# Optimization experiments

Measured on AMD Instinct MI355X. Metric: run time of the kernel, lower is better.

Reference implementation:

```python
import jax, jax.numpy as jnp
from jax import lax

D_MODEL = 1024
BATCH = 8
SEQ = 2048
DEPTH = 2

CTX_LEN = 256
GRID_W = 64
N_MOD = 9
D_FF = 2816
EPS = 1e-6
A_HEADS = 4
A_HEAD_DIM = 128
A_WIDTH = A_HEADS * A_HEAD_DIM
MLSTM_CHUNK = 128
CONV_W = 3
B_GROUPS = 4
B_GROUP_DIM = 128
B_WIDTH = B_GROUPS * B_GROUP_DIM
SGU_CHUNK = 128
EVEN_IN = 4 * A_WIDTH + 4 * A_HEADS + 2 * B_WIDTH
EVEN_MIX = A_WIDTH + B_WIDTH
C_HEADS = 16
C_KV_HEADS = 4
C_GROUP = C_HEADS // C_KV_HEADS
C_HEAD_DIM = 64
WINDOW = 128
ATTN_BLOCK = 128
ODD_QKV = (C_HEADS + 2 * C_KV_HEADS) * C_HEAD_DIM
ROPE_BASE = 10000.0
N_EVEN = (DEPTH + 1) // 2
N_ODD = DEPTH // 2


f32 = jnp.float32


def _rms_norm(t):
    tf = t.astype(f32)
    return (tf * lax.rsqrt(jnp.mean(tf * tf, axis=-1, keepdims=True) + EPS)).astype(t.dtype)


def _modulation(s, w, b):
    m = s @ w + b
    return m.reshape(s.shape[0], N_MOD, 1, D_MODEL)


def _modulate(h, shift, scale):
    return _rms_norm(h) * (1.0 + scale) + shift


def _swiglu(h, w_in, w_out):
    g, u = jnp.split(h @ w_in, 2, axis=-1)
    return (jax.nn.silu(g) * u) @ w_out


def _axial_rope_tables(T):
    rows = T // GRID_W
    row, col = jnp.meshgrid(jnp.arange(rows), jnp.arange(GRID_W), indexing='ij')
    n_freq = C_HEAD_DIM // 4
    inv = ROPE_BASE ** (-jnp.arange(n_freq, dtype=f32) / n_freq)
    ang = jnp.concatenate([row.reshape(-1, 1).astype(f32) * inv,
                           col.reshape(-1, 1).astype(f32) * inv], axis=-1)
    return jnp.cos(ang), jnp.sin(ang)


def _apply_rope(t, cos, sin):
    x1, x2 = t[..., 0::2], t[..., 1::2]
    cs = cos[None, :, None, :].astype(t.dtype)
    sn = sin[None, :, None, :].astype(t.dtype)
    return jnp.stack([x1 * cs - x2 * sn, x1 * sn + x2 * cs], axis=-1).reshape(t.shape)


def _centred_depthwise_conv(x, w):
    C = x.shape[-1]
    return lax.conv_general_dilated(x, w[:, None, :].astype(x.dtype), window_strides=(1,),
                                    padding=[(CONV_W // 2, CONV_W // 2)],
                                    dimension_numbers=('NWC', 'WIO', 'NWC'),
                                    feature_group_count=C)


def _zero_state(B_):
    return (jnp.zeros((B_, A_HEADS, A_HEAD_DIM, A_HEAD_DIM), f32),
            jnp.zeros((B_, A_HEADS, A_HEAD_DIM), f32),
            jnp.zeros((B_, A_HEADS), f32))


def _mlstm_chunkwise(q, k, v, ig, lf, state):
    B_, H, T, d = q.shape
    L = MLSTM_CHUNK
    N = T // L
    q = q.reshape(B_, H, N, L, d)
    k = k.reshape(B_, H, N, L, d)
    v = v.reshape(B_, H, N, L, d)
    ig = ig.reshape(B_, H, N, L)
    b = jnp.cumsum(lf.reshape(B_, H, N, L), axis=-1)
    g = b[..., -1]
    a = g[..., None] - b + ig
    m_loc = jnp.max(a, axis=-1)
    w = jnp.exp(a - m_loc[..., None])
    C_loc = jnp.einsum('bhnl,bhnld,bhnle->bhnde', w, k, v)
    n_loc = jnp.einsum('bhnl,bhnld->bhnd', w, k)

    def step(carry, xs):
        C, n, m = carry
        g_j, m_loc_j, C_loc_j, n_loc_j = xs
        m_new = jnp.maximum(g_j + m, m_loc_j)
        dec = jnp.exp(g_j + m - m_new)
        add = jnp.exp(m_loc_j - m_new)
        C_new = dec[..., None, None] * C + add[..., None, None] * C_loc_j
        n_new = dec[..., None] * n + add[..., None] * n_loc_j
        return (C_new, n_new, m_new), (C, n, m)

    xs = (jnp.moveaxis(g, 2, 0), jnp.moveaxis(m_loc, 2, 0),
          jnp.moveaxis(C_loc, 2, 0), jnp.moveaxis(n_loc, 2, 0))
    final, (C_prev, n_prev, m_prev) = lax.scan(step, state, xs)
    C_prev = jnp.moveaxis(C_prev, 0, 2)
    n_prev = jnp.moveaxis(n_prev, 0, 2)
    m_prev = jnp.moveaxis(m_prev, 0, 2)

    e = b + m_prev[..., None]
    tril = jnp.tril(jnp.ones((L, L), dtype=bool))
    Dm = jnp.where(tril, b[..., :, None] - b[..., None, :] + ig[..., None, :], -jnp.inf)
    m_t = jnp.maximum(e, jnp.max(Dm, axis=-1))
    S = jnp.einsum('bhntd,bhnsd->bhnts', q, k) * jnp.exp(Dm - m_t[..., None])
    inter = jnp.exp(e - m_t)
    num = (jnp.einsum('bhnts,bhnse->bhnte', S, v)
           + inter[..., None] * jnp.einsum('bhntd,bhnde->bhnte', q, C_prev))
    den = jnp.sum(S, axis=-1) + inter * jnp.einsum('bhntd,bhnd->bhnt', q, n_prev)
    h = num / jnp.maximum(jnp.abs(den), jnp.exp(-m_t))[..., None]
    return h.reshape(B_, H, T, d), final


def _flip(ts):
    return tuple(jnp.flip(t, axis=2) for t in ts)


def _even_stream_inputs(n, w_in, conv_w, gate_b):
    B_, T, _ = n.shape
    p = n @ w_in
    qk, v, o, gates, uv = jnp.split(
        p, [2 * A_WIDTH, 3 * A_WIDTH, 4 * A_WIDTH, 4 * A_WIDTH + 4 * A_HEADS], axis=-1)
    q, k = jnp.split(jax.nn.silu(_centred_depthwise_conv(qk, conv_w)), 2, axis=-1)

    def heads(t):
        return t.reshape(B_, T, A_HEADS, A_HEAD_DIM).transpose(0, 2, 1, 3).astype(f32)

    q, k, v = heads(q), heads(k) * (A_HEAD_DIM ** -0.5), heads(v)
    gt = (gates.astype(f32) + gate_b.reshape(-1).astype(f32)).reshape(B_, T, 4, A_HEADS).transpose(2, 0, 3, 1)
    fwd = (gt[0], jax.nn.log_sigmoid(gt[1]))
    bwd = (gt[2], jax.nn.log_sigmoid(gt[3]))
    return (q, k, v), fwd, bwd, o, uv


def _spatial_gating(uv, norm_g, ws, sb):
    u, v = jnp.split(jax.nn.gelu(uv), 2, axis=-1)
    v = _rms_norm(v) * norm_g
    B_, T, _ = v.shape
    vb = v.reshape(B_, T // SGU_CHUNK, SGU_CHUNK, B_GROUPS, B_GROUP_DIM)
    mixed = jnp.einsum('gpq,bnqgc->bnpgc', ws, vb) + sb.T[:, :, None]
    return u * mixed.reshape(B_, T, B_WIDTH)


def _even_output(hsum, o, uv, mnorm, sgu_g, ws, sb, w_out):
    B_, H, T, d = hsum.shape
    hn = hsum * lax.rsqrt(jnp.mean(hsum * hsum, axis=-1, keepdims=True) + EPS) * mnorm[None, :, None, :].astype(f32)
    h_a = jax.nn.sigmoid(o) * hn.transpose(0, 2, 1, 3).reshape(B_, T, A_WIDTH).astype(o.dtype)
    h_b = _spatial_gating(uv, sgu_g, ws, sb)
    return jnp.concatenate([h_a, h_b], axis=-1) @ w_out


def _even_mixer(nx, nc, w_in, w_out, conv_w, gate_b, mnorm, sgu_g, ws, sb, need_ctx):
    qkv_c, fw_c, bw_c, o_c, uv_c = _even_stream_inputs(nc, w_in, conv_w, gate_b)
    qkv_x, fw_x, bw_x, o_x, uv_x = _even_stream_inputs(nx, w_in, conv_w, gate_b)
    zero = _zero_state(nx.shape[0])
    hc_f, st_f = _mlstm_chunkwise(*qkv_c, *fw_c, zero)
    hc_b, st_b = _mlstm_chunkwise(*_flip(qkv_c), *_flip(bw_c), zero)
    hx_f, _ = _mlstm_chunkwise(*qkv_x, *fw_x, st_f)
    hx_b, _ = _mlstm_chunkwise(*_flip(qkv_x), *_flip(bw_x), st_b)
    yx = _even_output(hx_f + jnp.flip(hx_b, axis=2), o_x, uv_x, mnorm, sgu_g, ws, sb, w_out)
    yc = None
    if need_ctx:
        yc = _even_output(hc_f + jnp.flip(hc_b, axis=2), o_c, uv_c, mnorm, sgu_g, ws, sb, w_out)
    return yx, yc


def _softmax_with_sink(sink, *scores):
    ref = scores[0]
    s0 = jnp.broadcast_to(sink[None, :, :, None, None].astype(f32), ref.shape[:-1] + (1,))
    p = jax.nn.softmax(jnp.concatenate([s0] + [s.astype(f32) for s in scores], axis=-1), axis=-1)
    parts = []
    off = 1
    for s in scores:
        parts.append(p[..., off:off + s.shape[-1]])
        off += s.shape[-1]
    return parts


def _window_attention(q, k, v, kc, vc, sink):
    B_, T, _, _ = q.shape
    nb = T // ATTN_BLOCK
    scale = C_HEAD_DIM ** -0.5
    qb = (q * scale).reshape(B_, nb, ATTN_BLOCK, C_KV_HEADS, C_GROUP, C_HEAD_DIM).transpose(1, 0, 2, 3, 4, 5)
    pad = ((0, 0), (ATTN_BLOCK, ATTN_BLOCK), (0, 0), (0, 0))
    kp, vp = jnp.pad(k, pad), jnp.pad(v, pad)
    offs = jnp.arange(ATTN_BLOCK)
    band_offs = jnp.arange(3 * ATTN_BLOCK) - ATTN_BLOCK

    def block(args):
        qj, j = args
        start = j * ATTN_BLOCK
        kj = lax.dynamic_slice_in_dim(kp, start, 3 * ATTN_BLOCK, axis=1)
        vj = lax.dynamic_slice_in_dim(vp, start, 3 * ATTN_BLOCK, axis=1)
        qpos = start + offs
        kpos = start + band_offs
        valid = (jnp.abs(qpos[:, None] - kpos[None, :]) <= WINDOW) & (kpos[None, :] >= 0) & (kpos[None, :] < T)
        s_band = jnp.where(valid, jnp.einsum('bqhgd,bkhd->bhgqk', qj, kj).astype(f32), -jnp.inf)
        s_ctx = jnp.einsum('bqhgd,bkhd->bhgqk', qj, kc)
        p_ctx, p_band = _softmax_with_sink(sink, s_ctx, s_band)
        return (jnp.einsum('bhgqk,bkhd->bqhgd', p_ctx.astype(vc.dtype), vc)
                + jnp.einsum('bhgqk,bkhd->bqhgd', p_band.astype(vj.dtype), vj))

    out = lax.map(block, (qb, jnp.arange(nb)))
    return out.transpose(1, 0, 2, 3, 4, 5).reshape(B_, T, C_HEADS * C_HEAD_DIM)


def _context_attention(qc, kc, vc, sink):
    B_, Tc = qc.shape[:2]
    q = (qc * (C_HEAD_DIM ** -0.5)).reshape(B_, Tc, C_KV_HEADS, C_GROUP, C_HEAD_DIM)
    (p,) = _softmax_with_sink(sink, jnp.einsum('bqhgd,bkhd->bhgqk', q, kc))
    return jnp.einsum('bhgqk,bkhd->bqhgd', p.astype(vc.dtype), vc).reshape(B_, Tc, C_HEADS * C_HEAD_DIM)


def _odd_mixer(nx, nc, w_qkv, w_out, sink, cos, sin, need_ctx):
    B_, T, _ = nx.shape
    Tc = nc.shape[1]
    qdim = C_HEADS * C_HEAD_DIM
    kvdim = C_KV_HEADS * C_HEAD_DIM
    q, k, v = jnp.split(nx @ w_qkv, [qdim, qdim + kvdim], axis=-1)
    q = _apply_rope(q.reshape(B_, T, C_HEADS, C_HEAD_DIM), cos, sin)
    k = _apply_rope(k.reshape(B_, T, C_KV_HEADS, C_HEAD_DIM), cos, sin)
    v = v.reshape(B_, T, C_KV_HEADS, C_HEAD_DIM)
    kc, vc = jnp.split(nc @ w_qkv[:, qdim:], 2, axis=-1)
    kc = kc.reshape(B_, Tc, C_KV_HEADS, C_HEAD_DIM)
    vc = vc.reshape(B_, Tc, C_KV_HEADS, C_HEAD_DIM)
    sink = sink.reshape(C_KV_HEADS, C_GROUP)
    yx = _window_attention(q, k, v, kc, vc, sink) @ w_out
    yc = None
    if need_ctx:
        qc = (nc @ w_qkv[:, :qdim]).reshape(B_, Tc, C_HEADS, C_HEAD_DIM)
        yc = _context_attention(qc, kc, vc, sink) @ w_out
    return yx, yc


def setup_inputs(seed: int = 0) -> dict:
    key = jax.random.key(seed)
    ks = jax.random.split(key, 20)
    D = D_MODEL

    def nrm(k, shape, scale):
        return jax.random.normal(k, shape, jnp.float32) * scale
# ... rest of the reference not shown
```

## Files before the change

kernel.hip:

```cpp
#include <hip/hip_runtime.h>
#include <hip/hip_cooperative_groups.h>
#include <cstdio>
#include <cstdint>
namespace cg = cooperative_groups;
namespace pg8 {
#define PG8_LAS __attribute__((address_space(3)))
typedef unsigned short bf16_t;
typedef short bf16x8 __attribute__((ext_vector_type(8)));
typedef float f32x4 __attribute__((ext_vector_type(4)));
typedef unsigned u32x4 __attribute__((ext_vector_type(4)));
constexpr int BM = 256, BK = 64, HALF = 128, HTB = HALF * BK * 2  , STAGE_BYTES = 8 * HTB, NXCD = 8, WGM = 8;

__host__ __device__ __forceinline__ int lds_byte(int r, int c) { const int st = (r >> 4) * 2 + (c >> 5), rr = r & 15, cc = c & 31, ob = rr * 64 + cc * 2; return st * 1024 + (ob ^ (((ob >> 9) & 1) << 5)); }
__host__ __device__ __forceinline__ void stage_rc(int b, int& R, int& C) { const int st = b / 1024, sb = b % 1024, swz = sb ^ (((sb >> 9) & 1) << 5); R = (st >> 1) * 16 + swz / 64; C = (st & 1) * 32 + (swz % 64) / 2; }
__host__ __device__ __forceinline__ int perm32(int rho) { const int n = rho >> 4, i = rho & 15; return 8 * (i >> 2) + 4 * n + (i & 3); }

struct Unit { int pm, pn, k0, nt; };
struct Gemm { const bf16_t* A; const bf16_t* Bt; int M, N, K; };

struct StaticOrder {
    int nM, nN, nwg, G, c, ntf;
    __host__ __device__ void init(int M, int N, int G_, int c_, int K_) { nM = M / BM; nN = N / BM; nwg = nM * nN; G = G_; c = c_; ntf = K_ / BK; }
    __host__ __device__ __forceinline__ bool next(int i, Unit& u) const {
        const long L = (long)i * G + c; if (L >= nwg) return false;
// ... 201 lines not shown
__device__ __forceinline__ kargp kargs() { kargp p = (kargp)__builtin_amdgcn_kernarg_segment_ptr(); asm volatile("" : "+s"(p)); return p; }
#define KA(f) (kargs()->f)
typedef __bf16 bf16x2_t __attribute__((ext_vector_type(2)));
__device__ __forceinline__ unsigned pk2(float lo, float hi) { f32x2 v = {lo, hi}; bf16x2_t b = __builtin_convertvector(v, bf16x2_t); return __builtin_bit_cast(unsigned, b); }
__device__ __forceinline__ bf16_t f2bf(float f) { return (bf16_t)(pk2(f, 0.f) & 0xffffu); }
__device__ __forceinline__ float bf2f(bf16_t v) { return __uint_as_float(((unsigned)v) << 16); }
__device__ __forceinline__ float bflo(unsigned w) { return __uint_as_float(w << 16); }
__device__ __forceinline__ float bfhi(unsigned w) { return __uint_as_float(w & 0xffff0000u); }
__device__ __forceinline__ float silu_f(float v) { return v * __builtin_amdgcn_rcpf(1.f + __expf(-v)); }
__device__ __forceinline__ float sigmoid_f(float v) { return __builtin_amdgcn_rcpf(1.f + __expf(-v)); }
__device__ __forceinline__ float gelu_tanh(float v) {
    const float z = 0.7978845608028654f * (v + 0.044715f * v * v * v);
    const float t = 1.f - 2.f * __builtin_amdgcn_rcpf(1.f + __expf(2.f * z));
    return 0.5f * v * (1.f + t);
}
__device__ __forceinline__ float wave_sum(float v) {
#pragma unroll
    for (int o = 1; o < 64; o <<= 1) v += __shfl_xor(v, o);
    return v;
}
__device__ __forceinline__ float wave_max(float v) {
#pragma unroll
    for (int o = 1; o < 64; o <<= 1) v = fmaxf(v, __shfl_xor(v, o));
    return v;
}
__device__ __forceinline__ f32x4 mfma16(bf16x8 a, bf16x8 b, f32x4 c) { return __builtin_amdgcn_mfma_f32_16x16x32_bf16(a, b, c, 0, 0, 0); }
__device__ __forceinline__ bf16x8 ldsfrag(const LAS unsigned char* p) { return *(const LAS bf16x8*)p; }

namespace pg8 {
struct EpiSwiglu {
    static constexpr bool PERM = true, AFTER_DRAIN = false;
    bf16_t* O;
    __device__ __forceinline__ void operator()(const f32x4 (&acc)[2][2][4][2], const Unit& u, int wr, int wc, int fr, int fq) const {
        const int row0 = u.pm * BM + wr * 64 + fr, col0 = u.pn * 128 + wc * 32 + 8 * fq;
#pragma unroll
        for (int ai = 0; ai < 2; ++ai)
#pragma unroll
            for (int m = 0; m < 4; ++m) {
                bf16_t* rowp = O + (size_t)(row0 + ai * HALF + m * 16) * DFF + col0;
                const f32x4 g0 = acc[ai][0][m][0], g1 = acc[ai][0][m][1], u0 = acc[ai][1][m][0], u1 = acc[ai][1][m][1];
// ... 166 lines not shown
            if (r < I_SQ) { const int kb = r / 32, nb = r % 32; tr_item(KA(even_w_out), 1024, kb * 64, nb * 32, (bf16_t*)(ws + WS_WEOUT), 1024, nb * 32, scr, lane); continue; }
            r -= I_SQ;
            if (r < I_QKV) { const int kb = r / 48, nb = r % 48; tr_item(KA(odd_w_qkv), 1536, kb * 64, nb * 32, (bf16_t*)(ws + WS_WQKV), 1024, nb * 32, scr, lane); continue; }
            r -= I_QKV;
            { const int kb = r / 32, nb = r % 32; tr_item(KA(odd_w_out), 1024, kb * 64, nb * 32, (bf16_t*)(ws + WS_WOOUT), 1024, nb * 32, scr, lane); }
        }
    }
}

template <bool GATES>
__device__ __forceinline__ void norm_phase(LAS unsigned char* lds, const float* hx, const float* hc, bf16_t* A0, const float* modl, int shift_i, int scale_i, int nrows,
                                           const float* wg, const float* gate_b, float* gates, float* copy_c) {
    int tid_ = threadIdx.x; asm volatile("" : "+v"(tid_)); const int tid = tid_, lane = tid & 63, wid = __builtin_amdgcn_readfirstlane(tid >> 6), G = gridDim.x;
    LAS float* wgs = (LAS float*)lds;
    if (GATES) { for (int i = tid; i < 16 * 1024 / 4; i += NTHREADS) ((LAS f32x4*)wgs)[i] = ((const f32x4*)wg)[i]; __syncthreads(); }
    for (int R = blockIdx.x * 8 + wid; R < nrows; R += G * 8) {
        const bool isx = R < MX;
        const float* src = isx ? hx + (size_t)R * D : hc + (size_t)(R - MX) * D;
        const int bi = isx ? (R >> 11) : 8;
        const float* mb = modl + (size_t)bi * 9216;
        f32x4 v[4]; float ss = 0.f;
#pragma unroll
        for (int j = 0; j < 4; ++j) { v[j] = *(const f32x4*)(src + 256 * j + 4 * lane);
            if (copy_c && !isx) { v[j] += *(const f32x4*)(copy_c + (size_t)(R - MX) * D + 256 * j + 4 * lane); *(f32x4*)((float*)hc + (size_t)(R - MX) * D + 256 * j + 4 * lane) = v[j]; }
            ss += (v[j][0] * v[j][0] + v[j][1] * v[j][1]) + (v[j][2] * v[j][2] + v[j][3] * v[j][3]); }
        const float rstd = 1.0f / sqrtf(wave_sum(ss) * (1.f / D) + EPS);
#pragma unroll
        for (int j = 0; j < 4; ++j) {
            const f32x4 sc = *(const f32x4*)(mb + scale_i * 1024 + 256 * j + 4 * lane), sh = *(const f32x4*)(mb + shift_i * 1024 + 256 * j + 4 * lane);
            v[j] = v[j] * rstd * (sc + 1.f) + sh;
            u32x2 w; w.x = pk2(v[j][0], v[j][1]); w.y = pk2(v[j][2], v[j][3]);
            *(u32x2*)(A0 + (size_t)R * D + 256 * j + 4 * lane) = w;
        }
        if (GATES) {
            float mine = 0.f;
#pragma unroll 1
            for (int g = 0; g < 16; ++g) {
                float d = 0.f;
#pragma unroll
                for (int j = 0; j < 4; ++j) { const f32x4 w = *(const LAS f32x4*)(wgs + g * 1024 + 256 * j + 4 * lane); d += (v[j][0] * w[0] + v[j][1] * w[1]) + (v[j][2] * w[2] + v[j][3] * w[3]); }
// ... 146 lines not shown
                    sacc[jb] = (f32x4){0.f, 0.f, 0.f, 0.f};
                    if (dirc ? (jb >= widc) : (jb <= widc)) {
#pragma unroll
                        for (int ks = 0; ks < 4; ++ks) sacc[jb] = mfma16(af[ks], ldsfrag(lds + OFF_K + (16 * jb + r) * LDB + (32 * ks + 8 * q) * 2), sacc[jb]);
                    }
                }
            }
            {
                const int t = tid >> 2, part = tid & 3; float s = 0.f;
#pragma unroll
                for (int i = 0; i < 4; ++i) {
                    const u32x4 qv = *(const LAS u32x4*)(Qs + t * LD + part * 32 + i * 8);
                    const f32x4 n0 = *(const LAS f32x4*)(nvec + part * 32 + i * 8), n1 = *(const LAS f32x4*)(nvec + part * 32 + i * 8 + 4);
                    s += bflo(qv[0]) * n0[0] + bfhi(qv[0]) * n0[1] + bflo(qv[1]) * n0[2] + bfhi(qv[1]) * n0[3] + bflo(qv[2]) * n1[0] + bfhi(qv[2]) * n1[1] + bflo(qv[3]) * n1[2] + bfhi(qv[3]) * n1[3];
                }
                s += __shfl_xor(s, 1); s += __shfl_xor(s, 2);
                if (part == 0) qn[t] = s;
            }
#pragma unroll
            for (int it = 0; it < 4; ++it) { const int i = tid + NTHREADS * it; *(LAS u32x4*)(Kt + (i >> 4) * LD + (i & 15) * 8) = pt[it]; }
            __syncthreads();
            LAS bf16_t* Ss = Ks;
            float rs[4] = {0.f, 0.f, 0.f, 0.f};
            {
                const f32x4 rf = *(const LAS f32x4*)(rowf + 16 * wid + 4 * q);
                const int zb = dirc ? ((widc & 1) ? widc - 1 : -1) : ((widc & 1) ? -1 : widc + 1);
#pragma unroll
                for (int jb = 0; jb < 8; ++jb) {
                    if (dirc ? (jb >= widc) : (jb <= widc)) {
                        const int s = 16 * jb + r; const float dm = dmb[s];
#pragma unroll
                        for (int reg = 0; reg < 4; ++reg) { const int t = 16 * wid + 4 * q + reg;
                            const bool ok = dirc ? (s >= t) : (s <= t);
                            const float v = ok ? sacc[jb][reg] * __expf(rf[reg] + dm) : 0.f;
                            rs[reg] += v; Ss[t * LD + s] = f2bf(v); }
                    } else if (jb == zb) {
#pragma unroll
                        for (int reg = 0; reg < 4; ++reg) Ss[(16 * wid + 4 * q + reg) * LD + 16 * jb + r] = 0;
                    }
                }
#pragma unroll
                for (int reg = 0; reg < 4; ++reg) { rs[reg] += __shfl_xor(rs[reg], 1); rs[reg] += __shfl_xor(rs[reg], 2); rs[reg] += __shfl_xor(rs[reg], 4); rs[reg] += __shfl_xor(rs[reg], 8); }
            }
            {
                const int kh = widc >> 1;
                const f32x4 it4 = *(const LAS f32x4*)(inter + 16 * wid + 4 * q), qn4 = *(const LAS f32x4*)(qn + 16 * wid + 4 * q), en4 = *(const LAS f32x4*)(en + 16 * wid + 4 * q);
                bf16x8 qf[4];
#pragma unroll
                for (int ks = 0; ks < 4; ++ks) qf[ks] = ldsfrag(lds + OFF_Q + (16 * wid + r) * LDB + (32 * ks + 8 * q) * 2);
#pragma unroll
                for (int nt = 0; nt < 2; ++nt) {
                    f32x4 a1 = (f32x4){0.f, 0.f, 0.f, 0.f}, a2 = a1;
#pragma unroll
                    for (int ks = 0; ks < 4; ++ks) {
                        if (dirc ? (ks >= kh) : (ks <= kh)) a1 = mfma16(ldsfrag(lds + OFF_K + (16 * wid + r) * LDB + (32 * ks + 8 * q) * 2), ldsfrag(lds + OFF_VT + (16 * nt + r) * LDB + (32 * ks + 8 * q) * 2), a1);
                        a2 = mfma16(qf[ks], ldsfrag(lds + OFF_CT + (16 * nt + r) * LDB + (32 * ks + 8 * q) * 2), a2);
                    }
// ... 17 lines not shown
                for (int nt = 0; nt < 2; ++nt) {
                    Cacc[nt] = Cacc[nt] * dec;
#pragma unroll
                    for (int ks = 0; ks < 4; ++ks) Cacc[nt] = mfma16(kf[ks], ldsfrag(lds + OFF_VW + (16 * nt + r) * LDB + (32 * ks + 8 * q) * 2), Cacc[nt]);
                }
            }
            float nnew;
            {
                const int d = tid >> 2, part = tid & 3; float s = 0.f;
#pragma unroll
                for (int i = 0; i < 4; ++i) {
                    const u32x4 kv = *(const LAS u32x4*)(Kt + d * LD + part * 32 + i * 8);
                    const f32x4 w0 = *(const LAS f32x4*)(wl + part * 32 + i * 8), w1 = *(const LAS f32x4*)(wl + part * 32 + i * 8 + 4);
                    s += bflo(kv[0]) * w0[0] + bfhi(kv[0]) * w0[1] + bflo(kv[1]) * w0[2] + bfhi(kv[1]) * w0[3] + bflo(kv[2]) * w1[0] + bfhi(kv[2]) * w1[1] + bflo(kv[3]) * w1[2] + bfhi(kv[3]) * w1[3];
                }
                s += __shfl_xor(s, 1); s += __shfl_xor(s, 2);
                nnew = dec * nvec[d] + s;
            }
            __syncthreads();
#pragma unroll
            for (int nt = 0; nt < 2; ++nt) { u32x2 w; w.x = pk2(Cacc[nt][0], Cacc[nt][1]); w.y = pk2(Cacc[nt][2], Cacc[nt][3]); *(LAS u32x2*)(Ct + (16 * nt + r) * LD + 16 * wid + 4 * q) = w; }
            if ((tid & 3) == 0) nvec[tid >> 2] = nnew;
        }
        __syncthreads();
    }
}

__device__ __forceinline__ void sgu_phase(LAS unsigned char* lds, const bf16_t* P, const float* sgu_norm, const float* sgu_ws, const float* sgu_b, bf16_t* A1) {
    int tid_ = threadIdx.x; asm volatile("" : "+v"(tid_)); const int tid = tid_, lane = tid & 63, wid = __builtin_amdgcn_readfirstlane(tid >> 6), r = lane & 15, q = lane >> 4;
    constexpr int LD = 136, LDB = LD * 2, OFF_W = 0, OFF_V = 34816, OFF_R = 69632;
    LAS bf16_t* Ws = (LAS bf16_t*)(lds + OFF_W); LAS bf16_t* Vt = (LAS bf16_t*)(lds + OFF_V); LAS float* rstd = (LAS float*)(lds + OFF_R);
    for (int unit = blockIdx.x; unit < 576; unit += gridDim.x) {
        const int g = unit & 3, n = (unit >> 2) % 18, b = unit / 72;
        const int rbase = n < 2 ? MX + b * CTXL + n * 128 : b * SEQ + (n - 2) * 128;
        {
            const int tok = tid >> 2, part = tid & 3; float ss = 0.f;
            const bf16_t* pv = P + (size_t)(rbase + tok) * NEV + 2560 + part * 128;
#pragma unroll 4
            for (int i = 0; i < 16; ++i) { const u32x4 w = *(const u32x4*)(pv + i * 8);
#pragma unroll
                for (int k = 0; k < 4; ++k) { const float a0 = gelu_tanh(bflo(w[k])), a1 = gelu_tanh(bfhi(w[k])); ss += a0 * a0 + a1 * a1; } }
            ss += __shfl_xor(ss, 1); ss += __shfl_xor(ss, 2);
            if (part == 0) rstd[tok] = 1.0f / sqrtf(ss * (1.f / 512.f) + EPS);
        }
#pragma unroll
        for (int it = 0; it < 4; ++it) { const int i = tid + NTHREADS * it; const int p = i >> 4, sg = i & 15;
            const float* wp = sgu_ws + ((size_t)g * 128 + p) * 128 + sg * 8; const f32x4 w0 = *(const f32x4*)wp, w1 = *(const f32x4*)(wp + 4);
            u32x4 o; o.x = pk2(w0[0], w0[1]); o.y = pk2(w0[2], w0[3]); o.z = pk2(w1[0], w1[1]); o.w = pk2(w1[2], w1[3]);
            *(LAS u32x4*)(Ws + p * LD + sg * 8) = o; }
        __syncthreads();
#pragma unroll
        for (int it = 0; it < 4; ++it) { const int i = tid + NTHREADS * it; const int tq = i >> 4, sg = i & 15;
            const u32x4 w = *(const u32x4*)(P + (size_t)(rbase + tq) * NEV + 2560 + g * 128 + sg * 8);
            const float rq = rstd[tq];
            const f32x4 g0 = *(const f32x4*)(sgu_norm + g * 128 + sg * 8), g1 = *(const f32x4*)(sgu_norm + g * 128 + sg * 8 + 4);
            Vt[(sg * 8 + 0) * LD + tq] = f2bf(gelu_tanh(bflo(w[0])) * rq * g0[0]); Vt[(sg * 8 + 1) * LD + tq] = f2bf(gelu_tanh(bfhi(w[0])) * rq * g0[1]);
            Vt[(sg * 8 + 2) * LD + tq] = f2bf(gelu_tanh(bflo(w[1])) * rq * g0[2]); Vt[(sg * 8 + 3) * LD + tq] = f2bf(gelu_tanh(bfhi(w[1])) * rq * g0[3]);
            Vt[(sg * 8 + 4) * LD + tq] = f2bf(gelu_tanh(bflo(w[2])) * rq * g1[0]); Vt[(sg * 8 + 5) * LD + tq] = f2bf(gelu_tanh(bfhi(w[2])) * rq * g1[1]);
            Vt[(sg * 8 + 6) * LD + tq] = f2bf(gelu_tanh(bflo(w[3])) * rq * g1[2]); Vt[(sg * 8 + 7) * LD + tq] = f2bf(gelu_tanh(bfhi(w[3])) * rq * g1[3]); }
        __syncthreads();
        {
            bf16x8 af[4];
#pragma unroll
            for (int ks = 0; ks < 4; ++ks) af[ks] = ldsfrag(lds + OFF_W + (16 * wid + r) * LDB + (32 * ks + 8 * q) * 2);
            const f32x4 sb4 = *(const f32x4*)(sgu_b + g * 128 + 16 * wid + 4 * q);
#pragma unroll
            for (int jb = 0; jb < 8; ++jb) {
                f32x4 acc = (f32x4){0.f, 0.f, 0.f, 0.f};
#pragma unroll
                for (int ks = 0; ks < 4; ++ks) acc = mfma16(af[ks], ldsfrag(lds + OFF_V + (16 * jb + r) * LDB + (32 * ks + 8 * q) * 2), acc);
#pragma unroll
                for (int reg = 0; reg < 4; ++reg) { const int p = 16 * wid + 4 * q + reg; const size_t R = (size_t)(rbase + p);
                    const float uu = gelu_tanh(bf2f(P[R * NEV + 2048 + g * 128 + 16 * jb + r]));
                    A1[R * D + 512 + g * 128 + 16 * jb + r] = f2bf(uu * (acc[reg] + sb4[reg])); }
            }
        }
        __syncthreads();
    }
}

__device__ __forceinline__ void combine_phase(const bf16_t* Hdir, const bf16_t* P, const float* mnorm, bf16_t* A1) {
    int tid_ = threadIdx.x; asm volatile("" : "+v"(tid_)); const int tid = tid_, lane = tid & 63, wid = __builtin_amdgcn_readfirstlane(tid >> 6);
    for (int R = blockIdx.x * 8 + wid; R < MT; R += gridDim.x * 8) {
        const int col = lane * 8;
        const u32x4 h0 = *(const u32x4*)(Hdir + (size_t)R * 512 + col), h1 = *(const u32x4*)(Hdir + ((size_t)MT + R) * 512 + col);
        float a[8];
#pragma unroll
        for (int k = 0; k < 4; ++k) { a[2 * k] = bflo(h0[k]) + bflo(h1[k]); a[2 * k + 1] = bfhi(h0[k]) + bfhi(h1[k]); }
        float ss = 0.f;
#pragma unroll
        for (int k = 0; k < 8; ++k) ss += a[k] * a[k];
        ss += __shfl_xor(ss, 1); ss += __shfl_xor(ss, 2); ss += __shfl_xor(ss, 4); ss += __shfl_xor(ss, 8);
        const float rstd = 1.0f / sqrtf(ss * (1.f / 128.f) + EPS);
        const f32x4 m0 = *(const f32x4*)(mnorm + col), m1 = *(const f32x4*)(mnorm + col + 4);
        const u32x4 ov = *(const u32x4*)(P + (size_t)R * NEV + 1536 + col);
        u32x4 w;
        w.x = pk2(sigmoid_f(bflo(ov[0])) * a[0] * rstd * m0[0], sigmoid_f(bfhi(ov[0])) * a[1] * rstd * m0[1]);
        w.y = pk2(sigmoid_f(bflo(ov[1])) * a[2] * rstd * m0[2], sigmoid_f(bfhi(ov[1])) * a[3] * rstd * m0[3]);
        w.z = pk2(sigmoid_f(bflo(ov[2])) * a[4] * rstd * m1[0], sigmoid_f(bfhi(ov[2])) * a[5] * rstd * m1[1]);
        w.w = pk2(sigmoid_f(bflo(ov[3])) * a[6] * rstd * m1[2], sigmoid_f(bfhi(ov[3])) * a[7] * rstd * m1[3]);
        *(u32x4*)(A1 + (size_t)R * D + col) = w;
    }
}

__device__ __forceinline__ void attn_phase(LAS unsigned char* lds, const bf16_t* QKV, const float* sink, bf16_t* A1) {
    int tid_ = threadIdx.x; asm volatile("" : "+v"(tid_)); const int tid = tid_, lane = tid & 63, wid = __builtin_amdgcn_readfirstlane(tid >> 6), r = lane & 15, q = lane >> 4;
    constexpr int LK = 72, LKB = LK * 2, OFF_K = 0, OFF_V = 9216, OFF_P = 18432, PSZ = 64 * LKB;
    LAS bf16_t* Ks = (LAS bf16_t*)(lds + OFF_K); LAS bf16_t* Vt = (LAS bf16_t*)(lds + OFF_V);
    LAS bf16_t* Ps = (LAS bf16_t*)(lds + OFF_P + wid * PSZ);
    const LAS unsigned char* Pb = lds + OFF_P + wid * PSZ;
    for (int unit = blockIdx.x; unit < 512; unit += gridDim.x) {
        const int hk = unit & 3, j = (unit >> 2) & 15, b = unit >> 6;
        const int g = wid >> 1, hq = hk * 4 + g, tok0 = (wid & 1) * 64;
        const int qrow0 = b * SEQ + j * 128 + tok0;
        bf16x8 qf[4][2];
#pragma unroll
        for (int mt = 0; mt < 4; ++mt)
#pragma unroll
            for (int ks = 0; ks < 2; ++ks) qf[mt][ks] = *(const bf16x8*)(QKV + (size_t)(qrow0 + 16 * mt + r) * NQKV + hq * 64 + 32 * ks + 8 * q);
        float mrun[4][4], lrun[4][4]; f32x4 oacc[4][4];
        const float sk = sink[hq];
#pragma unroll
        for (int mt = 0; mt < 4; ++mt)
#pragma unroll
            for (int i = 0; i < 4; ++i) { mrun[mt][i] = sk; lrun[mt][i] = 1.f; oacc[mt][i] = (f32x4){0.f, 0.f, 0.f, 0.f}; }
        for (int ti = 0; ti < 10; ++ti) {
            int krow0, kpos0; bool band;
            if (ti < 4) { krow0 = MX + b * CTXL + ti * 64; kpos0 = 0; band = false; }
            else { const int kb = j - 1 + ((ti - 4) >> 1); if (kb < 0 || kb > 15) continue; kpos0 = kb * 128 + ((ti - 4) & 1) * 64; krow0 = b * SEQ + kpos0; band = (kb != j); }
            __syncthreads();
            {
                const int key = tid >> 3, sg = tid & 7;
                const bf16_t* kp = QKV + (size_t)(krow0 + key) * NQKV + 1024 + hk * 64 + sg * 8;
                const u32x4 kv = *(const u32x4*)kp; const u32x4 vv = *(const u32x4*)(kp + 256);
                *(LAS u32x4*)(Ks + key * LK + sg * 8) = kv;
#pragma unroll
                for (int w2 = 0; w2 < 4; ++w2) { Vt[(sg * 8 + 2 * w2) * LK + key] = (bf16_t)(vv[w2] & 0xffffu); Vt[(sg * 8 + 2 * w2 + 1) * LK + key] = (bf16_t)(vv[w2] >> 16); }
            }
            __syncthreads();
#pragma unroll
            for (int mt = 0; mt < 4; ++mt) {
                f32x4 s[4];
#pragma unroll
                for (int nt = 0; nt < 4; ++nt) {
                    const bf16x8 k0 = ldsfrag(lds + OFF_K + (16 * nt + r) * LKB + (8 * q) * 2), k1 = ldsfrag(lds + OFF_K + (16 * nt + r) * LKB + (32 + 8 * q) * 2);
                    f32x4 a = (f32x4){0.f, 0.f, 0.f, 0.f}; a = mfma16(qf[mt][0], k0, a); a = mfma16(qf[mt][1], k1, a); s[nt] = a;
                }
                if (band) {
#pragma unroll
                    for (int nt = 0; nt < 4; ++nt)
#pragma unroll
                        for (int i = 0; i < 4; ++i) { const int qp = j * 128 + tok0 + 16 * mt + 4 * q + i, kp = kpos0 + 16 * nt + r; const int df = qp - kp;
                            if (df > 128 || df < -128) s[nt][i] = -1e30f; }
                }
#pragma unroll
                for (int i = 0; i < 4; ++i) {
                    float mx = fmaxf(fmaxf(s[0][i], s[1][i]), fmaxf(s[2][i], s[3][i]));
                    mx = fmaxf(mx, __shfl_xor(mx, 1)); mx = fmaxf(mx, __shfl_xor(mx, 2)); mx = fmaxf(mx, __shfl_xor(mx, 4)); mx = fmaxf(mx, __shfl_xor(mx, 8));
                    const float mn = fmaxf(mrun[mt][i], mx), alpha = __expf(mrun[mt][i] - mn);
                    float rsum = 0.f;
#pragma unroll
                    for (int nt = 0; nt < 4; ++nt) { const float p = __expf(s[nt][i] - mn); rsum += p; Ps[(16 * mt + 4 * q + i) * LK + 16 * nt + r] = f2bf(p); }
                    rsum += __shfl_xor(rsum, 1); rsum += __shfl_xor(rsum, 2); rsum += __shfl_xor(rsum, 4); rsum += __shfl_xor(rsum, 8);
                    lrun[mt][i] = lrun[mt][i] * alpha + rsum; mrun[mt][i] = mn;
#pragma unroll
                    for (int nt = 0; nt < 4; ++nt) oacc[mt][nt][i] *= alpha;
                }
                asm volatile("" ::: "memory");
            }
#pragma unroll
            for (int nt = 0; nt < 4; ++nt) {
                const bf16x8 v0 = ldsfrag(lds + OFF_V + (16 * nt + r) * LKB + (8 * q) * 2), v1 = ldsfrag(lds + OFF_V + (16 * nt + r) * LKB + (32 + 8 * q) * 2);
#pragma unroll
                for (int mt = 0; mt < 4; ++mt) {
                    oacc[mt][nt] = mfma16(ldsfrag(Pb + (16 * mt + r) * LKB + (8 * q) * 2), v0, oacc[mt][nt]);
                    oacc[mt][nt] = mfma16(ldsfrag(Pb + (16 * mt + r) * LKB + (32 + 8 * q) * 2), v1, oacc[mt][nt]);
                }
            }
        }
#pragma unroll
        for (int mt = 0; mt < 4; ++mt)
#pragma unroll
            for (int i = 0; i < 4; ++i) { const float inv = 1.f / lrun[mt][i]; const size_t R = (size_t)(qrow0 + 16 * mt + 4 * q + i);
#pragma unroll
                for (int nt = 0; nt < 4; ++nt) A1[R * D + hq * 64 + 16 * nt + r] = f2bf(oacc[mt][nt][i] * inv); }
    }
    __syncthreads();
}

__device__ __forceinline__ void final_phase(float* out, const float* fnorm) {
    int tid_ = threadIdx.x; asm volatile("" : "+v"(tid_)); const int tid = tid_, lane = tid & 63, wid = __builtin_amdgcn_readfirstlane(tid >> 6);
    for (int R = blockIdx.x * 8 + wid; R < MX; R += gridDim.x * 8) {
        float* src = out + (size_t)R * D;
        f32x4 v[4]; float ss = 0.f;
#pragma unroll
        for (int j = 0; j < 4; ++j) { v[j] = *(const f32x4*)(src + 256 * j + 4 * lane); ss += (v[j][0] * v[j][0] + v[j][1] * v[j][1]) + (v[j][2] * v[j][2] + v[j][3] * v[j][3]); }
        const float rstd = 1.0f / sqrtf(wave_sum(ss) * (1.f / D) + EPS);
#pragma unroll
        for (int j = 0; j < 4; ++j) { const f32x4 w = *(const f32x4*)(fnorm + 256 * j + 4 * lane); *(f32x4*)(src + 256 * j + 4 * lane) = v[j] * rstd * w; }
    }
// ... 233 lines not shown
```

Before: 2.406 ms.

## Use DPP reductions, prefetch norm/attention tiles, transpose MFMA operands, restructure SGU units

Result: faster. 2.308 ms (-4.1%).

```diff
diff --git a/kernel.hip b/kernel.hip
--- a/kernel.hip
+++ b/kernel.hip
@@ -239,16 +239,11 @@
     const float t = 1.f - 2.f * __builtin_amdgcn_rcpf(1.f + __expf(2.f * z));
     return 0.5f * v * (1.f + t);
 }
-__device__ __forceinline__ float wave_sum(float v) {
-#pragma unroll
-    for (int o = 1; o < 64; o <<= 1) v += __shfl_xor(v, o);
-    return v;
-}
-__device__ __forceinline__ float wave_max(float v) {
-#pragma unroll
-    for (int o = 1; o < 64; o <<= 1) v = fmaxf(v, __shfl_xor(v, o));
-    return v;
-}
+template <int CTRL> __device__ __forceinline__ float dppf(float v) { return __builtin_bit_cast(float, __builtin_amdgcn_update_dpp(0, __builtin_bit_cast(int, v), CTRL, 0xf, 0xf, false)); }
+__device__ __forceinline__ float row16_sum(float v) { v += dppf<0xB1>(v); v += dppf<0x4E>(v); v += dppf<0x141>(v); v += dppf<0x140>(v); return v; }
+__device__ __forceinline__ float row16_max(float v) { v = fmaxf(v, dppf<0xB1>(v)); v = fmaxf(v, dppf<0x4E>(v)); v = fmaxf(v, dppf<0x141>(v)); v = fmaxf(v, dppf<0x140>(v)); return v; }
+__device__ __forceinline__ float wave_sum(float v) { v = row16_sum(v); v += __shfl_xor(v, 16); v += __shfl_xor(v, 32); return v; }
+__device__ __forceinline__ float wave_max(float v) { v = row16_max(v); v = fmaxf(v, __shfl_xor(v, 16)); v = fmaxf(v, __shfl_xor(v, 32)); return v; }
 __device__ __forceinline__ f32x4 mfma16(bf16x8 a, bf16x8 b, f32x4 c) { return __builtin_amdgcn_mfma_f32_16x16x32_bf16(a, b, c, 0, 0, 0); }
 __device__ __forceinline__ bf16x8 ldsfrag(const LAS unsigned char* p) { return *(const LAS bf16x8*)p; }
 
@@ -445,16 +440,22 @@
     int tid_ = threadIdx.x; asm volatile("" : "+v"(tid_)); const int tid = tid_, lane = tid & 63, wid = __builtin_amdgcn_readfirstlane(tid >> 6), G = gridDim.x;
     LAS float* wgs = (LAS float*)lds;
     if (GATES) { for (int i = tid; i < 16 * 1024 / 4; i += NTHREADS) ((LAS f32x4*)wgs)[i] = ((const f32x4*)wg)[i]; __syncthreads(); }
-    for (int R = blockIdx.x * 8 + wid; R < nrows; R += G * 8) {
+    const int R0 = blockIdx.x * 8 + wid, RS = G * 8;
+    f32x4 vn[4], pn[4];
+#define NORM_LOAD(R_) do { const bool isx_ = (R_) < MX; const float* src_ = isx_ ? hx + (size_t)(R_) * D : hc + (size_t)((R_) - MX) * D; \
+        _Pragma("unroll") for (int j = 0; j < 4; ++j) { vn[j] = *(const f32x4*)(src_ + 256 * j + 4 * lane); \
+            pn[j] = (copy_c && !isx_) ? *(const f32x4*)(copy_c + (size_t)((R_) - MX) * D + 256 * j + 4 * lane) : (f32x4){0.f, 0.f, 0.f, 0.f}; } } while (0)
+    if (R0 < nrows) NORM_LOAD(R0);
+    for (int R = R0; R < nrows; R += RS) {
         const bool isx = R < MX;
-        const float* src = isx ? hx + (size_t)R * D : hc + (size_t)(R - MX) * D;
         const int bi = isx ? (R >> 11) : 8;
         const float* mb = modl + (size_t)bi * 9216;
         f32x4 v[4]; float ss = 0.f;
 #pragma unroll
-        for (int j = 0; j < 4; ++j) { v[j] = *(const f32x4*)(src + 256 * j + 4 * lane);
-            if (copy_c && !isx) { v[j] += *(const f32x4*)(copy_c + (size_t)(R - MX) * D + 256 * j + 4 * lane); *(f32x4*)((float*)hc + (size_t)(R - MX) * D + 256 * j + 4 * lane) = v[j]; }
+        for (int j = 0; j < 4; ++j) { v[j] = vn[j] + pn[j];
+            if (copy_c && !isx) *(f32x4*)((float*)hc + (size_t)(R - MX) * D + 256 * j + 4 * lane) = v[j];
             ss += (v[j][0] * v[j][0] + v[j][1] * v[j][1]) + (v[j][2] * v[j][2] + v[j][3] * v[j][3]); }
+        if (R + RS < nrows) NORM_LOAD(R + RS);
         const float rstd = 1.0f / sqrtf(wave_sum(ss) * (1.f / D) + EPS);
 #pragma unroll
         for (int j = 0; j < 4; ++j) {
@@ -631,7 +632,7 @@
                     const f32x4 n0 = *(const LAS f32x4*)(nvec + part * 32 + i * 8), n1 = *(const LAS f32x4*)(nvec + part * 32 + i * 8 + 4);
                     s += bflo(qv[0]) * n0[0] + bfhi(qv[0]) * n0[1] + bflo(qv[1]) * n0[2] + bfhi(qv[1]) * n0[3] + bflo(qv[2]) * n1[0] + bfhi(qv[2]) * n1[1] + bflo(qv[3]) * n1[2] + bfhi(qv[3]) * n1[3];
                 }
-                s += __shfl_xor(s, 1); s += __shfl_xor(s, 2);
+                s += dppf<0xB1>(s); s += dppf<0x4E>(s);
                 if (part == 0) qn[t] = s;
             }
 #pragma unroll
@@ -657,7 +658,7 @@
                     }
                 }
 #pragma unroll
-                for (int reg = 0; reg < 4; ++reg) { rs[reg] += __shfl_xor(rs[reg], 1); rs[reg] += __shfl_xor(rs[reg], 2); rs[reg] += __shfl_xor(rs[reg], 4); rs[reg] += __shfl_xor(rs[reg], 8); }
+                for (int reg = 0; reg < 4; ++reg) rs[reg] = row16_sum(rs[reg]);
             }
             {
                 const int kh = widc >> 1;
@@ -705,7 +706,7 @@
                     const f32x4 w0 = *(const LAS f32x4*)(wl + part * 32 + i * 8), w1 = *(const LAS f32x4*)(wl + part * 32 + i * 8 + 4);
                     s += bflo(kv[0]) * w0[0] + bfhi(kv[0]) * w0[1] + bflo(kv[1]) * w0[2] + bfhi(kv[1]) * w0[3] + bflo(kv[2]) * w1[0] + bfhi(kv[2]) * w1[1] + bflo(kv[3]) * w1[2] + bfhi(kv[3]) * w1[3];
                 }
-                s += __shfl_xor(s, 1); s += __shfl_xor(s, 2);
+                s += dppf<0xB1>(s); s += dppf<0x4E>(s);
                 nnew = dec * nvec[d] + s;
             }
             __syncthreads();
@@ -721,8 +722,8 @@
     int tid_ = threadIdx.x; asm volatile("" : "+v"(tid_)); const int tid = tid_, lane = tid & 63, wid = __builtin_amdgcn_readfirstlane(tid >> 6), r = lane & 15, q = lane >> 4;
     constexpr int LD = 136, LDB = LD * 2, OFF_W = 0, OFF_V = 34816, OFF_R = 69632;
     LAS bf16_t* Ws = (LAS bf16_t*)(lds + OFF_W); LAS bf16_t* Vt = (LAS bf16_t*)(lds + OFF_V); LAS float* rstd = (LAS float*)(lds + OFF_R);
-    for (int unit = blockIdx.x; unit < 576; unit += gridDim.x) {
-        const int g = unit & 3, n = (unit >> 2) % 18, b = unit / 72;
+    for (int unit = (int)gridDim.x - 1 - (int)blockIdx.x; unit < 144; unit += gridDim.x) {
+        const int n = unit % 18, b = unit / 18;
         const int rbase = n < 2 ? MX + b * CTXL + n * 128 : b * SEQ + (n - 2) * 128;
         {
             const int tok = tid >> 2, part = tid & 3; float ss = 0.f;
@@ -731,42 +732,45 @@
             for (int i = 0; i < 16; ++i) { const u32x4 w = *(const u32x4*)(pv + i * 8);
 #pragma unroll
                 for (int k = 0; k < 4; ++k) { const float a0 = gelu_tanh(bflo(w[k])), a1 = gelu_tanh(bfhi(w[k])); ss += a0 * a0 + a1 * a1; } }
-            ss += __shfl_xor(ss, 1); ss += __shfl_xor(ss, 2);
+            ss += dppf<0xB1>(ss); ss += dppf<0x4E>(ss);
             if (part == 0) rstd[tok] = 1.0f / sqrtf(ss * (1.f / 512.f) + EPS);
         }
-#pragma unroll
-        for (int it = 0; it < 4; ++it) { const int i = tid + NTHREADS * it; const int p = i >> 4, sg = i & 15;
-            const float* wp = sgu_ws + ((size_t)g * 128 + p) * 128 + sg * 8; const f32x4 w0 = *(const f32x4*)wp, w1 = *(const f32x4*)(wp + 4);
-            u32x4 o; o.x = pk2(w0[0], w0[1]); o.y = pk2(w0[2], w0[3]); o.z = pk2(w1[0], w1[1]); o.w = pk2(w1[2], w1[3]);
-            *(LAS u32x4*)(Ws + p * LD + sg * 8) = o; }
-        __syncthreads();
-#pragma unroll
-        for (int it = 0; it < 4; ++it) { const int i = tid + NTHREADS * it; const int tq = i >> 4, sg = i & 15;
-            const u32x4 w = *(const u32x4*)(P + (size_t)(rbase + tq) * NEV + 2560 + g * 128 + sg * 8);
-            const float rq = rstd[tq];
-            const f32x4 g0 = *(const f32x4*)(sgu_norm + g * 128 + sg * 8), g1 = *(const f32x4*)(sgu_norm + g * 128 + sg * 8 + 4);
-            Vt[(sg * 8 + 0) * LD + tq] = f2bf(gelu_tanh(bflo(w[0])) * rq * g0[0]); Vt[(sg * 8 + 1) * LD + tq] = f2bf(gelu_tanh(bfhi(w[0])) * rq * g0[1]);
-            Vt[(sg * 8 + 2) * LD + tq] = f2bf(gelu_tanh(bflo(w[1])) * rq * g0[2]); Vt[(sg * 8 + 3) * LD + tq] = f2bf(gelu_tanh(bfhi(w[1])) * rq * g0[3]);
-            Vt[(sg * 8 + 4) * LD + tq] = f2bf(gelu_tanh(bflo(w[2])) * rq * g1[0]); Vt[(sg * 8 + 5) * LD + tq] = f2bf(gelu_tanh(bfhi(w[2])) * rq * g1[1]);
-            Vt[(sg * 8 + 6) * LD + tq] = f2bf(gelu_tanh(bflo(w[3])) * rq * g1[2]); Vt[(sg * 8 + 7) * LD + tq] = f2bf(gelu_tanh(bfhi(w[3])) * rq * g1[3]); }
-        __syncthreads();
-        {
-            bf16x8 af[4];
-#pragma unroll
-            for (int ks = 0; ks < 4; ++ks) af[ks] = ldsfrag(lds + OFF_W + (16 * wid + r) * LDB + (32 * ks + 8 * q) * 2);
-            const f32x4 sb4 = *(const f32x4*)(sgu_b + g * 128 + 16 * wid + 4 * q);
-#pragma unroll
-            for (int jb = 0; jb < 8; ++jb) {
-                f32x4 acc = (f32x4){0.f, 0.f, 0.f, 0.f};
-#pragma unroll
-                for (int ks = 0; ks < 4; ++ks) acc = mfma16(af[ks], ldsfrag(lds + OFF_V + (16 * jb + r) * LDB + (32 * ks + 8 * q) * 2), acc);
-#pragma unroll
-                for (int reg = 0; reg < 4; ++reg) { const int p = 16 * wid + 4 * q + reg; const size_t R = (size_t)(rbase + p);
-                    const float uu = gelu_tanh(bf2f(P[R * NEV + 2048 + g * 128 + 16 * jb + r]));
-                    A1[R * D + 512 + g * 128 + 16 * jb + r] = f2bf(uu * (acc[reg] + sb4[reg])); }
-            }
-        }
-        __syncthreads();
+#pragma unroll 1
+        for (int g = 0; g < 4; ++g) {
+#pragma unroll
+            for (int it = 0; it < 4; ++it) { const int i = tid + NTHREADS * it; const int p = i >> 4, sg = i & 15;
+                const float* wp = sgu_ws + ((size_t)g * 128 + p) * 128 + sg * 8; const f32x4 w0 = *(const f32x4*)wp, w1 = *(const f32x4*)(wp + 4);
+                u32x4 o; o.x = pk2(w0[0], w0[1]); o.y = pk2(w0[2], w0[3]); o.z = pk2(w1[0], w1[1]); o.w = pk2(w1[2], w1[3]);
+                *(LAS u32x4*)(Ws + p * LD + sg * 8) = o; }
+            if (g == 0) __syncthreads();
+#pragma unroll
+            for (int it = 0; it < 4; ++it) { const int i = tid + NTHREADS * it; const int tq = i >> 4, sg = i & 15;
+                const u32x4 w = *(const u32x4*)(P + (size_t)(rbase + tq) * NEV + 2560 + g * 128 + sg * 8);
+                const float rq = rstd[tq];
+                const f32x4 g0 = *(const f32x4*)(sgu_norm + g * 128 + sg * 8), g1 = *(const f32x4*)(sgu_norm + g * 128 + sg * 8 + 4);
+                Vt[(sg * 8 + 0) * LD + tq] = f2bf(gelu_tanh(bflo(w[0])) * rq * g0[0]); Vt[(sg * 8 + 1) * LD + tq] = f2bf(gelu_tanh(bfhi(w[0])) * rq * g0[1]);
+                Vt[(sg * 8 + 2) * LD + tq] = f2bf(gelu_tanh(bflo(w[1])) * rq * g0[2]); Vt[(sg * 8 + 3) * LD + tq] = f2bf(gelu_tanh(bfhi(w[1])) * rq * g0[3]);
+                Vt[(sg * 8 + 4) * LD + tq] = f2bf(gelu_tanh(bflo(w[2])) * rq * g1[0]); Vt[(sg * 8 + 5) * LD + tq] = f2bf(gelu_tanh(bfhi(w[2])) * rq * g1[1]);
+                Vt[(sg * 8 + 6) * LD + tq] = f2bf(gelu_tanh(bflo(w[3])) * rq * g1[2]); Vt[(sg * 8 + 7) * LD + tq] = f2bf(gelu_tanh(bfhi(w[3])) * rq * g1[3]); }
+            __syncthreads();
+            {
+                bf16x8 wf[4];
+#pragma unroll
+                for (int ks = 0; ks < 4; ++ks) wf[ks] = ldsfrag(lds + OFF_W + (16 * wid + r) * LDB + (32 * ks + 8 * q) * 2);
+                const float sbp = sgu_b[g * 128 + 16 * wid + r];
+                const size_t R = (size_t)(rbase + 16 * wid + r);
+#pragma unroll
+                for (int jb = 0; jb < 8; ++jb) {
+                    f32x4 acc = (f32x4){0.f, 0.f, 0.f, 0.f};
+#pragma unroll
+                    for (int ks = 0; ks < 4; ++ks) acc = mfma16(ldsfrag(lds + OFF_V + (16 * jb + r) * LDB + (32 * ks + 8 * q) * 2), wf[ks], acc);
+                    const u32x2 uu = *(const u32x2*)(P + R * NEV + 2048 + g * 128 + 16 * jb + 4 * q);
+                    u32x2 w; w.x = pk2(gelu_tanh(bflo(uu.x)) * (acc[0] + sbp), gelu_tanh(bfhi(uu.x)) * (acc[1] + sbp)); w.y = pk2(gelu_tanh(bflo(uu.y)) * (acc[2] + sbp), gelu_tanh(bfhi(uu.y)) * (acc[3] + sbp));
+                    *(u32x2*)(A1 + R * D + 512 + g * 128 + 16 * jb + 4 * q) = w;
+                }
+            }
+            __syncthreads();
+        }
     }
 }
 
@@ -781,7 +785,7 @@
         float ss = 0.f;
 #pragma unroll
         for (int k = 0; k < 8; ++k) ss += a[k] * a[k];
-        ss += __shfl_xor(ss, 1); ss += __shfl_xor(ss, 2); ss += __shfl_xor(ss, 4); ss += __shfl_xor(ss, 8);
+        ss = row16_sum(ss);
         const float rstd = 1.0f / sqrtf(ss * (1.f / 128.f) + EPS);
         const f32x4 m0 = *(const f32x4*)(mnorm + col), m1 = *(const f32x4*)(mnorm + col + 4);
         const u32x4 ov = *(const u32x4*)(P + (size_t)R * NEV + 1536 + col);
@@ -801,6 +805,7 @@
     LAS bf16_t* Ps = (LAS bf16_t*)(lds + OFF_P + wid * PSZ);
     const LAS unsigned char* Pb = lds + OFF_P + wid * PSZ;
     for (int unit = blockIdx.x; unit < 512; unit += gridDim.x) {
+        asm volatile("" : "+s"(QKV), "+s"(A1));
         const int hk = unit & 3, j = (unit >> 2) & 15, b = unit >> 6;
         const int g = wid >> 1, hq = hk * 4 + g, tok0 = (wid & 1) * 64;
         const int qrow0 = b * SEQ + j * 128 + tok0;
@@ -809,72 +814,83 @@
         for (int mt = 0; mt < 4; ++mt)
 #pragma unroll
             for (int ks = 0; ks < 2; ++ks) qf[mt][ks] = *(const bf16x8*)(QKV + (size_t)(qrow0 + 16 * mt + r) * NQKV + hq * 64 + 32 * ks + 8 * q);
-        float mrun[4][4], lrun[4][4]; f32x4 oacc[4][4];
+        float mrun[4], lrun[4]; f32x4 oacc[4][4];
         const float sk = sink[hq];
 #pragma unroll
-        for (int mt = 0; mt < 4; ++mt)
-#pragma unroll
-            for (int i = 0; i < 4; ++i) { mrun[mt][i] = sk; lrun[mt][i] = 1.f; oacc[mt][i] = (f32x4){0.f, 0.f, 0.f, 0.f}; }
-        for (int ti = 0; ti < 10; ++ti) {
-            int krow0, kpos0; bool band;
-            if (ti < 4) { krow0 = MX + b * CTXL + ti * 64; kpos0 = 0; band = false; }
-            else { const int kb = j - 1 + ((ti - 4) >> 1); if (kb < 0 || kb > 15) continue; kpos0 = kb * 128 + ((ti - 4) & 1) * 64; krow0 = b * SEQ + kpos0; band = (kb != j); }
+        for (int mt = 0; mt < 4; ++mt) { mrun[mt] = sk; lrun[mt] = 1.f;
+#pragma unroll
+            for (int dt = 0; dt < 4; ++dt) oacc[dt][mt] = (f32x4){0.f, 0.f, 0.f, 0.f}; }
+        const int tfirst = 0, tlast = (j == 15) ? 7 : 9;
+        u32x4 kvn, vvn;
+        const unsigned voffk = (unsigned)(((tid >> 3) * NQKV + (tid & 7) * 8) * 2);
+#define ATTN_TILE_ROW(ti_) ((ti_) < 4 ? MX + b * CTXL + (ti_) * 64 : b * SEQ + (j - 1 + (((ti_) - 4) >> 1)) * 128 + (((ti_) - 4) & 1) * 64)
+#define ATTN_LOAD(ti_) do { const char* kp_ = (const char*)(QKV + (size_t)ATTN_TILE_ROW(ti_) * NQKV + 1024 + hk * 64); kvn = *(const u32x4*)(kp_ + voffk); vvn = *(const u32x4*)(kp_ + 512 + voffk); } while (0)
+        ATTN_LOAD(tfirst);
+        for (int ti = tfirst; ti <= tlast; ++ti) {
+            if (j == 0 && (ti == 4 || ti == 5)) continue;
+            int kpos0; bool band;
+            if (ti < 4) { kpos0 = 0; band = false; }
+            else { const int kb = j - 1 + ((ti - 4) >> 1); kpos0 = kb * 128 + ((ti - 4) & 1) * 64; band = (kb != j); }
             __syncthreads();
             {
                 const int key = tid >> 3, sg = tid & 7;
-                const bf16_t* kp = QKV + (size_t)(krow0 + key) * NQKV + 1024 + hk * 64 + sg * 8;
-                const u32x4 kv = *(const u32x4*)kp; const u32x4 vv = *(const u32x4*)(kp + 256);
-                *(LAS u32x4*)(Ks + key * LK + sg * 8) = kv;
-#pragma unroll
-                for (int w2 = 0; w2 < 4; ++w2) { Vt[(sg * 8 + 2 * w2) * LK + key] = (bf16_t)(vv[w2] & 0xffffu); Vt[(sg * 8 + 2 * w2 + 1) * LK + key] = (bf16_t)(vv[w2] >> 16); }
-            }
+                *(LAS u32x4*)(Ks + key * LK + sg * 8) = kvn;
+#pragma unroll
+                for (int w2 = 0; w2 < 4; ++w2) { Vt[(sg * 8 + 2 * w2) * LK + key] = (bf16_t)(vvn[w2] & 0xffffu); Vt[(sg * 8 + 2 * w2 + 1) * LK + key] = (bf16_t)(vvn[w2] >> 16); }
+            }
+            { int tn = ti + 1; if (j == 0 && tn == 4) tn = 6; if (tn <= tlast) ATTN_LOAD(tn); }
             __syncthreads();
+            {
+                bf16x8 kf0[4];
+#pragma unroll
+                for (int nt = 0; nt < 4; ++nt) kf0[nt] = ldsfrag(lds + OFF_K + (16 * nt + r) * LKB + (8 * q) * 2);
+#pragma unroll
+                for (int mt = 0; mt < 4; ++mt) {
+                    f32x4 s[4];
+#pragma unroll
+                    for (int nt = 0; nt < 4; ++nt) { f32x4 a = (f32x4){0.f, 0.f, 0.f, 0.f}; a = mfma16(kf0[nt], qf[mt][0], a); a = mfma16(ldsfrag(lds + OFF_K + (16 * nt + r) * LKB + (32 + 8 * q) * 2), qf[mt][1], a); s[nt] = a; }
+                    if (band) {
+                        const int qp = j * 128 + tok0 + 16 * mt + r;
+#pragma unroll
+                        for (int nt = 0; nt < 4; ++nt)
+#pragma unroll
+                            for (int i = 0; i < 4; ++i) { const int df = qp - (kpos0 + 16 * nt + 4 * q + i); if (df > 128 || df < -128) s[nt][i] = -1e30f; }
+                    }
+                    float mx = fmaxf(fmaxf(fmaxf(s[0][0], s[0][1]), fmaxf(s[0][2], s[0][3])), fmaxf(fmaxf(s[1][0], s[1][1]), fmaxf(s[1][2], s[1][3])));
+                    mx = fmaxf(mx, fmaxf(fmaxf(fmaxf(s[2][0], s[2][1]), fmaxf(s[2][2], s[2][3])), fmaxf(fmaxf(s[3][0], s[3][1]), fmaxf(s[3][2], s[3][3]))));
+                    mx = fmaxf(mx, __shfl_xor(mx, 16)); mx = fmaxf(mx, __shfl_xor(mx, 32));
+                    const float mn = fmaxf(mrun[mt], mx), alpha = __expf(mrun[mt] - mn);
+                    float rsum = 0.f;
+#pragma unroll
+                    for (int nt = 0; nt < 4; ++nt) {
+                        const float p0 = __expf(s[nt][0] - mn), p1 = __expf(s[nt][1] - mn), p2 = __expf(s[nt][2] - mn), p3 = __expf(s[nt][3] - mn);
+                        rsum += (p0 + p1) + (p2 + p3);
+                        u32x2 w; w.x = pk2(p0, p1); w.y = pk2(p2, p3);
+                        *(LAS u32x2*)(Ps + (16 * mt + r) * LK + 16 * nt + 4 * q) = w;
+                    }
+                    rsum += __shfl_xor(rsum, 16); rsum += __shfl_xor(rsum, 32);
+                    lrun[mt] = lrun[mt] * alpha + rsum; mrun[mt] = mn;
+#pragma unroll
+                    for (int dt = 0; dt < 4; ++dt) oacc[dt][mt] *= alpha;
+                    asm volatile("" ::: "memory");
+                }
+            }
 #pragma unroll
             for (int mt = 0; mt < 4; ++mt) {
-                f32x4 s[4];
-#pragma unroll
-                for (int nt = 0; nt < 4; ++nt) {
-                    const bf16x8 k0 = ldsfrag(lds + OFF_K + (16 * nt + r) * LKB + (8 * q) * 2), k1 = ldsfrag(lds + OFF_K + (16 * nt + r) * LKB + (32 + 8 * q) * 2);
-                    f32x4 a = (f32x4){0.f, 0.f, 0.f, 0.f}; a = mfma16(qf[mt][0], k0, a); a = mfma16(qf[mt][1], k1, a); s[nt] = a;
-                }
-                if (band) {
-#pragma unroll
-                    for (int nt = 0; nt < 4; ++nt)
-#pragma unroll
-                        for (int i = 0; i < 4; ++i) { const int qp = j * 128 + tok0 + 16 * mt + 4 * q + i, kp = kpos0 + 16 * nt + r; const int df = qp - kp;
-                            if (df > 128 || df < -128) s[nt][i] = -1e30f; }
-                }
-#pragma unroll
-                for (int i = 0; i < 4; ++i) {
-                    float mx = fmaxf(fmaxf(s[0][i], s[1][i]), fmaxf(s[2][i], s[3][i]));
-                    mx = fmaxf(mx, __shfl_xor(mx, 1)); mx = fmaxf(mx, __shfl_xor(mx, 2)); mx = fmaxf(mx, __shfl_xor(mx, 4)); mx = fmaxf(mx, __shfl_xor(mx, 8));
-                    const float mn = fmaxf(mrun[mt][i], mx), alpha = __expf(mrun[mt][i] - mn);
-                    float rsum = 0.f;
-#pragma unroll
-                    for (int nt = 0; nt < 4; ++nt) { const float p = __expf(s[nt][i] - mn); rsum += p; Ps[(16 * mt + 4 * q + i) * LK + 16 * nt + r] = f2bf(p); }
-                    rsum += __shfl_xor(rsum, 1); rsum += __shfl_xor(rsum, 2); rsum += __shfl_xor(rsum, 4); rsum += __shfl_xor(rsum, 8);
-                    lrun[mt][i] = lrun[mt][i] * alpha + rsum; mrun[mt][i] = mn;
-#pragma unroll
-                    for (int nt = 0; nt < 4; ++nt) oacc[mt][nt][i] *= alpha;
+                const bf16x8 p0 = ldsfrag(Pb + (16 * mt + r) * LKB + (8 * q) * 2), p1 = ldsfrag(Pb + (16 * mt + r) * LKB + (32 + 8 * q) * 2);
+#pragma unroll
+                for (int dt = 0; dt < 4; ++dt) {
+                    oacc[dt][mt] = mfma16(ldsfrag(lds + OFF_V + (16 * dt + r) * LKB + (8 * q) * 2), p0, oacc[dt][mt]);
+                    oacc[dt][mt] = mfma16(ldsfrag(lds + OFF_V + (16 * dt + r) * LKB + (32 + 8 * q) * 2), p1, oacc[dt][mt]);
                 }
                 asm volatile("" ::: "memory");
             }
-#pragma unroll
-            for (int nt = 0; nt < 4; ++nt) {
-                const bf16x8 v0 = ldsfrag(lds + OFF_V + (16 * nt + r) * LKB + (8 * q) * 2), v1 = ldsfrag(lds + OFF_V + (16 * nt + r) * LKB + (32 + 8 * q) * 2);
-#pragma unroll
-                for (int mt = 0; mt < 4; ++mt) {
-                    oacc[mt][nt] = mfma16(ldsfrag(Pb + (16 * mt + r) * LKB + (8 * q) * 2), v0, oacc[mt][nt]);
-                    oacc[mt][nt] = mfma16(ldsfrag(Pb + (16 * mt + r) * LKB + (32 + 8 * q) * 2), v1, oacc[mt][nt]);
-                }
-            }
-        }
-#pragma unroll
-        for (int mt = 0; mt < 4; ++mt)
-#pragma unroll
-            for (int i = 0; i < 4; ++i) { const float inv = 1.f / lrun[mt][i]; const size_t R = (size_t)(qrow0 + 16 * mt + 4 * q + i);
-#pragma unroll
-                for (int nt = 0; nt < 4; ++nt) A1[R * D + hq * 64 + 16 * nt + r] = f2bf(oacc[mt][nt][i] * inv); }
+        }
+#pragma unroll
+        for (int mt = 0; mt < 4; ++mt) { const float inv = 1.f / lrun[mt]; const size_t R = (size_t)(qrow0 + 16 * mt + r);
+#pragma unroll
+            for (int dt = 0; dt < 4; ++dt) { const f32x4 o = oacc[dt][mt] * inv; u32x2 w; w.x = pk2(o[0], o[1]); w.y = pk2(o[2], o[3]);
+                *(u32x2*)(A1 + R * D + hq * 64 + 16 * dt + 4 * q) = w; } }
     }
     __syncthreads();
 }
```
